# Kernel tuning notes

Measured on AMD Instinct MI355X. Metric: run time of the kernel, lower is better.

The kernel has to match this reference:

```python
"""One inference step of a two-layer hybrid streaming encoder trunk (Griffin-style gated parallel branches).

Each layer (pre-RMSNorm, plain residual adds):
  h = x + 1/2 * SwiGLU_1(RMSNorm(x))                               (macaron half-step FFN)
  n = RMSNorm(h); z = n @ W_in   (one combined projection, columns split among all mixers and gates)
    branch A: Conformer conv module  GLU -> causal depthwise conv (width 31) -> LayerNorm -> swish -> proj to D
    branch B: gMLP spatial gating    u * (W_s LN(v) + b), 128-position chunks, 4 groups, lower-triangular W_s -> proj to D
    branch C: multi-scale pooling    trailing means over 2/4/8/16 frames minus token -> per-group linear -> per-channel scale -> proj to D
    merge:   (g_A*y_A + g_B*y_B + g_C*y_C) @ W_out, g_* = sigmoid(n @ W_g + b_g) (per-channel, one per branch)
  h = h + 1/2 * SwiGLU_2(RMSNorm(h))
  h = h + sigmoid(RMSNorm(h) @ W_pg) * (p[i] @ W_pe)                 (per-layer input embedding)
Final RMSNorm.

Inputs:
  x_prompt (BATCH, SEQ, D_MODEL)            first frames of BATCH new streams, positions 0..SEQ-1
  x_sample (DEC_BATCH, DEC_SEQ, D_MODEL)    next frames of DEC_BATCH streams, positions PAST_LEN..PAST_LEN+DEC_SEQ-1
  p_prompt (DEPTH, BATCH, SEQ, 256), p_sample (DEPTH, DEC_BATCH, DEC_SEQ, 256)
  cache_conv (DEPTH, DEC_BATCH, 30, 512)    last 30 GLU-output rows feeding each layer's depthwise conv
  cache_pool (DEPTH, DEC_BATCH, 15, 512)    last 15 pooling-branch input rows
  weights stacked with a leading DEPTH axis (final_norm: (D_MODEL,))
Outputs (tuple):
  y_prompt        (BATCH, SEQ, D_MODEL)
  y_sample        (DEC_BATCH, DEC_SEQ, D_MODEL)
  conv_prompt     (DEPTH, BATCH, 30, 512)       conv buffer left by the prompt
  conv_sample     (DEPTH, DEC_BATCH, 30, 512)   updated conv buffer
  pool_prompt     (DEPTH, BATCH, 15, 512)
  pool_sample     (DEPTH, DEC_BATCH, 15, 512)
  sgu_v_prompt    (DEPTH, BATCH, 128, 512)      normalised v rows of the prompt's last 128-chunk
  sgu_v_sample    (DEPTH, DEC_BATCH, DEC_SEQ, 512)  normalised v rows of the new (open) 128-chunk
"""
import jax, jax.numpy as jnp
from jax import lax

D_MODEL = 1024
BATCH = 2
SEQ = 8192
DEPTH = 2
DEC_BATCH = 32
DEC_SEQ = 64
PAST_LEN = 2048

D_PLE = 256
D_FF = 2816
WA = 512
CONV_W = 31
CONV_HIST = CONV_W - 1
WB = 512
SGU_GROUPS = 4
SGU_CHUNK = 128
SGU_GC = WB // SGU_GROUPS
WC = 512
POOL_WINDOWS = (2, 4, 8, 16)
POOL_GROUPS = len(POOL_WINDOWS)
POOL_GC = WC // POOL_GROUPS
POOL_HIST = max(POOL_WINDOWS) - 1
N_BRANCH = 3
D_IN = 2 * WA + 2 * WB + WC + N_BRANCH * D_MODEL
EPS = 1e-6


def rmsnorm(x, g):
    x32 = x.astype(jnp.float32)
    y = x32 * lax.rsqrt(jnp.mean(x32 * x32, axis=-1, keepdims=True) + EPS)
    return (y * g.astype(jnp.float32)).astype(x.dtype)


def layernorm(x, g, b):
    x32 = x.astype(jnp.float32)
    mu = jnp.mean(x32, axis=-1, keepdims=True)
    xc = x32 - mu
    y = xc * lax.rsqrt(jnp.mean(xc * xc, axis=-1, keepdims=True) + EPS)
    return (y * g.astype(jnp.float32) + b.astype(jnp.float32)).astype(x.dtype)


def swiglu(x, w_gate, w_up, w_down):
    return (jax.nn.silu(x @ w_gate) * (x @ w_up)) @ w_down


def conv_module(a, b, hist, dw_w, dw_b, ln_g, ln_b, w_out):
    z = a * jax.nn.sigmoid(b)
    full = jnp.concatenate([hist.astype(z.dtype), z], axis=1)
    y = lax.conv_general_dilated(full, dw_w[:, None, :].astype(z.dtype), window_strides=(1,),
                                 padding='VALID', dimension_numbers=('NWC', 'WIO', 'NWC'),
                                 feature_group_count=WA) + dw_b
    y = jax.nn.silu(layernorm(y, ln_g, ln_b))
    return y @ w_out, full[:, -CONV_HIST:]


def spatial_gating(u, vn, w_s, b_s):
    B, S, _ = vn.shape
    n_chunks = -(-S // SGU_CHUNK)
    pad = n_chunks * SGU_CHUNK - S
    vp = jnp.pad(vn, ((0, 0), (0, pad), (0, 0))).reshape(B, n_chunks, SGU_CHUNK, SGU_GROUPS, SGU_GC)
    mask = jnp.tril(jnp.ones((SGU_CHUNK, SGU_CHUNK), dtype=bool))
    ws = jnp.where(mask[None], w_s, jnp.zeros_like(w_s))
    s = jnp.einsum('gij,bnjgc->bnigc', ws, vp) + b_s.T[None, None, :, :, None]
    s = s.reshape(B, n_chunks * SGU_CHUNK, WB)[:, :S]
    return u * s


def pool_mixer(c, hist, start, w_lin, scale, w_out):
    B, S, _ = c.shape
    full = jnp.concatenate([hist.astype(c.dtype), c], axis=1)
    cs = jnp.cumsum(full.astype(jnp.float32), axis=1)
    cs = jnp.concatenate([jnp.zeros((B, 1, WC), jnp.float32), cs], axis=1)
    pos = start + jnp.arange(S)
    means = []
    for g, w in enumerate(POOL_WINDOWS):
        cg = cs[..., g * POOL_GC:(g + 1) * POOL_GC]
        hi = cg[:, POOL_HIST + 1:POOL_HIST + 1 + S]
        lo = cg[:, POOL_HIST + 1 - w:POOL_HIST + 1 - w + S]
        cnt = jnp.minimum(pos + 1, w).astype(jnp.float32)[None, :, None]
        means.append((hi - lo) / cnt)
    mean = jnp.concatenate(means, axis=-1)
    d = (mean - c.astype(jnp.float32)).astype(c.dtype).reshape(B, S, POOL_GROUPS, POOL_GC)
    y = jnp.einsum('bsgc,gcd->bsgd', d, w_lin).reshape(B, S, WC) * scale
    return y @ w_out, full[:, -POOL_HIST:]


def layer(x, p, conv_hist, pool_hist, start, prm):
    h = x + 0.5 * swiglu(rmsnorm(x, prm['ffn1_norm']), prm['ffn1_w_gate'], prm['ffn1_w_up'], prm['ffn1_w_down'])
    n = rmsnorm(h, prm['mix_norm'])
    z = n @ prm['w_in']
    a, b, u, v, c, gl = jnp.split(z, [WA, 2 * WA, 2 * WA + WB, 2 * WA + 2 * WB, 2 * WA + 2 * WB + WC], axis=-1)
    gates = jax.nn.sigmoid(gl + prm['gate_b'])
    g_a, g_b, g_c = jnp.split(gates, N_BRANCH, axis=-1)
    y_a, conv_state = conv_module(a, b, conv_hist, prm['conv_dw_w'], prm['conv_dw_b'],
                                  prm['conv_ln_g'], prm['conv_ln_b'], prm['conv_w_out'])
    vn = layernorm(v, prm['sgu_ln_g'], prm['sgu_ln_b'])
    y_b = spatial_gating(u, vn, prm['sgu_w_s'], prm['sgu_b_s']) @ prm['sgu_w_out']
    y_c, pool_state = pool_mixer(c, pool_hist, start, prm['pool_w'], prm['pool_scale'], prm['pool_w_out'])
    h = h + (g_a * y_a + g_b * y_b + g_c * y_c) @ prm['w_out']
    h = h + 0.5 * swiglu(rmsnorm(h, prm['ffn2_norm']), prm['ffn2_w_gate'], prm['ffn2_w_up'], prm['ffn2_w_down'])
    h = h + jax.nn.sigmoid(rmsnorm(h, prm['pe_norm']) @ prm['pe_w_gate']) * (p @ prm['pe_w_proj'])
    S = x.shape[1]
    cur = ((S - 1) // SGU_CHUNK) * SGU_CHUNK
    return h, conv_state, pool_state, vn[:, cur:]


def setup_inputs(seed: int = 0) -> dict:
    key = jax.random.key(seed)
    ks = iter(jax.random.split(key, 48))
    L = DEPTH

    def nrm(shape, scale):
        return jax.random.normal(next(ks), shape, jnp.float32) * scale

    def gain(shape):
        return 1.0 + nrm(shape, 0.02)

    return {
        "x_prompt": nrm((BATCH, SEQ, D_MODEL), 1.0),
        "x_sample": nrm((DEC_BATCH, DEC_SEQ, D_MODEL), 1.0),
        "p_prompt": nrm((DEPTH, BATCH, SEQ, D_PLE), 1.0),
        "p_sample": nrm((DEPTH, DEC_BATCH, DEC_SEQ, D_PLE), 1.0),
        "cache_conv": nrm((DEPTH, DEC_BATCH, CONV_HIST, WA), 0.5),
        "cache_pool": nrm((DEPTH, DEC_BATCH, POOL_HIST, WC), 1.0),
        "ffn1_norm": gain((L, D_MODEL)),
        "ffn1_w_gate": nrm((L, D_MODEL, D_FF), D_MODEL ** -0.5),
        "ffn1_w_up": nrm((L, D_MODEL, D_FF), D_MODEL ** -0.5),
        "ffn1_w_down": nrm((L, D_FF, D_MODEL), D_FF ** -0.5),
        "mix_norm": gain((L, D_MODEL)),
        "w_in": nrm((L, D_MODEL, D_IN), D_MODEL ** -0.5),
        "gate_b": nrm((L, N_BRANCH * D_MODEL), 0.1),
        "conv_dw_w": nrm((L, CONV_W, WA), CONV_W ** -0.5),
        "conv_dw_b": nrm((L, WA), 0.02),
        "conv_ln_g": gain((L, WA)),
        "conv_ln_b": nrm((L, WA), 0.02),
        "conv_w_out": nrm((L, WA, D_MODEL), WA ** -0.5),
        "sgu_ln_g": gain((L, WB)),
        "sgu_ln_b": nrm((L, WB), 0.02),
        "sgu_w_s": nrm((L, SGU_GROUPS, SGU_CHUNK, SGU_CHUNK), SGU_CHUNK ** -0.5),
        "sgu_b_s": gain((L, SGU_GROUPS, SGU_CHUNK)),
        "sgu_w_out": nrm((L, WB, D_MODEL), WB ** -0.5),
        "pool_w": nrm((L, POOL_GROUPS, POOL_GC, POOL_GC), POOL_GC ** -0.5),
        "pool_scale": gain((L, WC)),
        "pool_w_out": nrm((L, WC, D_MODEL), WC ** -0.5),
        "w_out": nrm((L, D_MODEL, D_MODEL), D_MODEL ** -0.5),
        "ffn2_norm": gain((L, D_MODEL)),
        "ffn2_w_gate": nrm((L, D_MODEL, D_FF), D_MODEL ** -0.5),
        "ffn2_w_up": nrm((L, D_MODEL, D_FF), D_MODEL ** -0.5),
        "ffn2_w_down": nrm((L, D_FF, D_MODEL), D_FF ** -0.5),
        "pe_norm": gain((L, D_MODEL)),
        "pe_w_gate": nrm((L, D_MODEL, D_MODEL), D_MODEL ** -0.5),
        "pe_w_proj": nrm((L, D_PLE, D_MODEL), D_PLE ** -0.5),
        "final_norm": gain((D_MODEL,)),
    }


def reference(x_prompt, x_sample, p_prompt, p_sample, cache_conv, cache_pool,
              ffn1_norm, ffn1_w_gate, ffn1_w_up, ffn1_w_down, mix_norm, w_in, gate_b,
              conv_dw_w, conv_dw_b, conv_ln_g, conv_ln_b, conv_w_out,
              sgu_ln_g, sgu_ln_b, sgu_w_s, sgu_b_s, sgu_w_out,
              pool_w, pool_scale, pool_w_out, w_out,
              ffn2_norm, ffn2_w_gate, ffn2_w_up, ffn2_w_down,
              pe_norm, pe_w_gate, pe_w_proj, final_norm):
    bp = x_prompt.shape[0]
    conv_zero = jnp.zeros((bp, CONV_HIST, WA), x_prompt.dtype)
    pool_zero = jnp.zeros((bp, POOL_HIST, WC), x_prompt.dtype)
    hp, hs = x_prompt, x_sample
    conv_p, conv_s, pool_p, pool_s, v_p, v_s = [], [], [], [], [], []
    for i in range(DEPTH):
        prm = {
            'ffn1_norm': ffn1_norm[i], 'ffn1_w_gate': ffn1_w_gate[i], 'ffn1_w_up': ffn1_w_up[i],
            'ffn1_w_down': ffn1_w_down[i], 'mix_norm': mix_norm[i], 'w_in': w_in[i], 'gate_b': gate_b[i],
            'conv_dw_w': conv_dw_w[i], 'conv_dw_b': conv_dw_b[i], 'conv_ln_g': conv_ln_g[i],
            'conv_ln_b': conv_ln_b[i], 'conv_w_out': conv_w_out[i],
            'sgu_ln_g': sgu_ln_g[i], 'sgu_ln_b': sgu_ln_b[i], 'sgu_w_s': sgu_w_s[i], 'sgu_b_s': sgu_b_s[i],
            'sgu_w_out': sgu_w_out[i], 'pool_w': pool_w[i], 'pool_scale': pool_scale[i],
            'pool_w_out': pool_w_out[i], 'w_out': w_out[i],
            'ffn2_norm': ffn2_norm[i], 'ffn2_w_gate': ffn2_w_gate[i], 'ffn2_w_up': ffn2_w_up[i],
            'ffn2_w_down': ffn2_w_down[i], 'pe_norm': pe_norm[i], 'pe_w_gate': pe_w_gate[i],
            'pe_w_proj': pe_w_proj[i],
        }
        hp, cp, pp, vp = layer(hp, p_prompt[i], conv_zero, pool_zero, 0, prm)
        hs, cs, ps, vs = layer(hs, p_sample[i], cache_conv[i], cache_pool[i], PAST_LEN, prm)
        conv_p.append(cp); conv_s.append(cs); pool_p.append(pp); pool_s.append(ps)
        v_p.append(vp); v_s.append(vs)
    y_prompt = rmsnorm(hp, final_norm)
    y_sample = rmsnorm(hs, final_norm)
    return (y_prompt, y_sample, jnp.stack(conv_p), jnp.stack(conv_s), jnp.stack(pool_p),
            jnp.stack(pool_s), jnp.stack(v_p), jnp.stack(v_s))
```

## Files before the change

### kernel.hip

```cpp
#include <hip/hip_runtime.h>
#include <hip/hip_cooperative_groups.h>
#include <cstdio>
#include <cstdint>
namespace cg = cooperative_groups;

#ifndef MK_N_LAUNCHES
#define MK_N_LAUNCHES 1
#endif
#ifndef REP_MASK
#define REP_MASK 0u
#endif
#ifndef G_SP2
#define G_SP2 true
#endif
#ifndef G_ALIGN
#define G_ALIGN true
#endif

#define LAS __attribute__((address_space(3)))
typedef unsigned short bf16_t;
typedef short bf16x8 __attribute__((ext_vector_type(8)));
typedef float f32x4 __attribute__((ext_vector_type(4)));
typedef unsigned u32x4 __attribute__((ext_vector_type(4)));
typedef unsigned u32x2 __attribute__((ext_vector_type(2)));
// ... 269 lines not shown
            }
    }
};
struct EpiScale {
    bf16_t* O; int ldo; const float* scale;
    __device__ __forceinline__ void operator()(AccRef acc, const Unit& u, int wr, int wc, int fr, int fq) const {
        const int col0 = u.pn * 256 + EPI_COLW;
        f32x4 bv[2][2];
#pragma unroll
        for (int bj = 0; bj < 2; ++bj)
#pragma unroll
            for (int n = 0; n < 2; ++n) bv[bj][n] = *(const f32x4*)(scale + col0 + bj * HALF + n * 4);
#pragma unroll
        for (int ai = 0; ai < 2; ++ai)
#pragma unroll
            for (int m = 0; m < 4; ++m) {
                bf16_t* p = O + (size_t)EPI_ROW(u, ai, m) * ldo + col0;
#pragma unroll
                for (int bj = 0; bj < 2; ++bj) {
                    float h[8];
#pragma unroll
                    for (int n = 0; n < 2; ++n)
#pragma unroll
                        for (int j = 0; j < 4; ++j) h[n * 4 + j] = acc[ai][bj][m][n][j] * bv[bj][n][j];
                    *(u32x4*)(p + bj * HALF) = pack8(h);
                }
            }
    }
};
struct EpiRes {
    float* H; bf16_t* NBo; float* sso; float s, sw;
    __device__ __forceinline__ void operator()(AccRef acc, const Unit& u, int wr, int wc, int fr, int fq) const {
        const int col0 = u.pn * 256 + EPI_COLW;
#pragma unroll
        for (int ai = 0; ai < 2; ++ai)
#pragma unroll
            for (int m = 0; m < 4; ++m) {
                const int row = EPI_ROW(u, ai, m);
                float* p = H + (size_t)row * D + col0;
                float q = 0.f;
#pragma unroll
                for (int bj = 0; bj < 2; ++bj) {
                    float h[8];
#pragma unroll
                    for (int n = 0; n < 2; ++n) { f32x4* qp = (f32x4*)(p + bj * HALF + n * 4); f32x4 v = *qp; v += acc[ai][bj][m][n] * s; *qp = v;
#pragma unroll
                        for (int j = 0; j < 4; ++j) { h[n * 4 + j] = v[j]; q += v[j] * v[j]; } }
                    *(u32x4*)(NBo + (size_t)row * D + col0 + bj * HALF) = pack8(h);
                }
                q += __shfl_xor(q, 16); q += __shfl_xor(q, 32);
                if (fq == 0) atomicAdd(sso + row, q * sw);
            }
    }
};
struct EpiT {
    float* T;
    __device__ __forceinline__ void operator()(AccRef acc, const Unit& u, int wr, int wc, int fr, int fq) const {
        const int col0 = u.pn * 256 + EPI_COLW;
#pragma unroll
        for (int ai = 0; ai < 2; ++ai)
#pragma unroll
            for (int m = 0; m < 4; ++m) {
                float* p = T + (size_t)EPI_ROW(u, ai, m) * D + col0;
#pragma unroll
                for (int bj = 0; bj < 2; ++bj)
#pragma unroll
                    for (int n = 0; n < 2; ++n) *(f32x4*)(p + bj * HALF + n * 4) = acc[ai][bj][m][n];
            }
    }
};
struct EpiPE {
    float* H; const float* T; float s; const float* ss; bf16_t* NBo; float* sso;
    __device__ __forceinline__ void operator()(AccRef acc, const Unit& u, int wr, int wc, int fr, int fq) const {
        const int col0 = u.pn * 256 + EPI_COLW;
#pragma unroll
        for (int ai = 0; ai < 2; ++ai)
#pragma unroll
            for (int m = 0; m < 4; ++m) {
                const int row = EPI_ROW(u, ai, m); const float rs = EPI_RS(ss, row);
                const size_t off = (size_t)row * D + col0;
                float q = 0.f;
#pragma unroll
                for (int bj = 0; bj < 2; ++bj) {
                    float h[8];
#pragma unroll
                    for (int n = 0; n < 2; ++n) {
                        f32x4* qp = (f32x4*)(H + off + bj * HALF + n * 4); const f32x4 t = *(const f32x4*)(T + off + bj * HALF + n * 4); f32x4 v = *qp;
#pragma unroll
                        for (int j = 0; j < 4; ++j) { v[j] += s * sigmoidf_(rs * acc[ai][bj][m][n][j]) * t[j]; h[n * 4 + j] = v[j]; q += v[j] * v[j]; }
                        *qp = v;
                    }
                    *(u32x4*)(NBo + off + bj * HALF) = pack8(h);
                }
                q += __shfl_xor(q, 16); q += __shfl_xor(q, 32);
                if (fq == 0) atomicAdd(sso + row, q * s);
            }
    }
};
struct EpiMerge {
    const bf16_t* ZG; bf16_t* O;
    __device__ __forceinline__ void operator()(AccRef acc, const Unit& u, int wr, int wc, int fr, int fq) const {
        const int col0 = u.pn * 256 + EPI_COLW;
#pragma unroll
        for (int ai = 0; ai < 2; ++ai)
#pragma unroll
            for (int m = 0; m < 4; ++m) {
                const size_t row = (size_t)EPI_ROW(u, ai, m);
                const bf16_t* gp = ZG + row * ZGW + u.pass * 1024 + col0;
#pragma unroll
                for (int bj = 0; bj < 2; ++bj) {
                    float g0[8], f[8];
                    unpack8(*(const u32x4*)(gp + bj * HALF), g0);
                    if (u.pass < 2) {
                        float g1[8]; unpack8(*(const u32x4*)(gp + 1024 + bj * HALF), g1);
#pragma unroll
                        for (int e = 0; e < 8; ++e) f[e] = fmaxf(g0[e], 1e-30f) * __builtin_amdgcn_rcpf(fmaxf(g1[e], 1e-30f));
                    } else {
#pragma unroll
                        for (int e = 0; e < 8; ++e) f[e] = fmaxf(g0[e], 1e-30f);
                    }
#pragma unroll
                    for (int n = 0; n < 2; ++n)
#pragma unroll
                        for (int j = 0; j < 4; ++j) acc[ai][bj][m][n][j] *= f[n * 4 + j];
                    if (u.pass == 2) {
                        float h[8];
#pragma unroll
                        for (int n = 0; n < 2; ++n)
#pragma unroll
                            for (int j = 0; j < 4; ++j) h[n * 4 + j] = acc[ai][bj][m][n][j];
                        *(u32x4*)(O + row * D + col0 + bj * HALF) = pack8(h);
                    }
                }
            }
    }
};

struct EpiMergeWT {
    const bf16_t* ZG; bf16_t* O; unsigned* cntM; int samel2;
    __device__ __forceinline__ void operator()(AccRef acc, const Unit& u, int wr, int wc, int fr, int fq) const {
        const int col0 = u.pn * 256 + EPI_COLW;
        const __amdgpu_buffer_rsrc_t rm = __builtin_amdgcn_make_buffer_rsrc((void*)O, 0, (int)((size_t)18432 * D * 2), 0x00020000);
#pragma unroll
        for (int ai = 0; ai < 2; ++ai)
#pragma unroll
            for (int m = 0; m < 4; ++m) {
                const size_t row = (size_t)EPI_ROW(u, ai, m);
                const bf16_t* gp = ZG + row * ZGW + u.pass * 1024 + col0;
#pragma unroll
                for (int bj = 0; bj < 2; ++bj) {
                    float g0[8], f[8];
                    unpack8(*(const u32x4*)(gp + bj * HALF), g0);
                    if (u.pass < 2) {
                        float g1[8]; unpack8(*(const u32x4*)(gp + 1024 + bj * HALF), g1);
#pragma unroll
                        for (int e = 0; e < 8; ++e) f[e] = fmaxf(g0[e], 1e-30f) * __builtin_amdgcn_rcpf(fmaxf(g1[e], 1e-30f));
                    } else {
#pragma unroll
                        for (int e = 0; e < 8; ++e) f[e] = fmaxf(g0[e], 1e-30f);
                    }
#pragma unroll
                    for (int n = 0; n < 2; ++n)
#pragma unroll
                        for (int j = 0; j < 4; ++j) acc[ai][bj][m][n][j] *= f[n * 4 + j];
                    if (u.pass == 2) {
                        float h[8];
#pragma unroll
                        for (int n = 0; n < 2; ++n)
#pragma unroll
                            for (int j = 0; j < 4; ++j) h[n * 4 + j] = acc[ai][bj][m][n][j];
                        HANDOFF_STORE(pack8(h), rm, (unsigned)((row * D + col0 + bj * HALF) * 2), samel2);
                    }
// ... 73 lines not shown
    bf16x8 At[4][2], B0[2][2], B1[2][2];
#define FFN_K(u) ((u).kind == 0 ? K0 : ((u).kind == 1 ? K1 : K2))
#define FFN_UA(u) ((const char*)((u).kind == 0 ? fa.Agu : ((u).kind == 1 ? (const bf16_t*)fa.HID : fa.Ape)) + (size_t)(u).pm * (size_t)(256 * 2) * FFN_K(u))
#define FFN_UB(u) ((const char*)((u).kind == 0 ? fa.Bgu : ((u).kind == 1 ? fa.Bdn : fa.Bpe)) + (size_t)(u).pn * (size_t)(256 * 2) * FFN_K(u))
#define FFN_V(arr, u, i) ((u).kind == 0 ? arr[0][i] : ((u).kind == 1 ? arr[1][i] : arr[2][i]))
    for (;;) {
#pragma unroll
    for (int a = 0; a < 2; ++a)
#pragma unroll
        for (int b = 0; b < 2; ++b)
#pragma unroll
            for (int m = 0; m < 4; ++m)
#pragma unroll
                for (int n = 0; n < 2; ++n) acc[a][b][m][n] = (f32x4){0.f, 0.f, 0.f, 0.f};
    const char* cA = FFN_UA(cur); const char* cB = FFN_UB(cur);
    size_t chs = (size_t)HALF * 2 * FFN_K(cur);
    unsigned cvA0 = FFN_V(vA, cur, 0), cvA1 = FFN_V(vA, cur, 1), cvB0 = FFN_V(vB, cur, 0), cvB1 = FFN_V(vB, cur, 1);
    int nt = FFN_K(cur) / BK;
    FFN_READY(cur);
    PG8_STAGE(PG8_SB(0, 0), cB, cvB0, cvB1); PG8_STAGE(PG8_SB(0, 1), cB + chs, cvB0, cvB1); PG8_STAGE(PG8_SA(0, 0), cA, cvA0, cvA1); PG8_STAGE(PG8_SA(0, 1), cA + chs, cvA0, cvA1);
    if (wr == 1) PG8_BAR;
    PG8_WAIT_V(2); PG8_BAR;
    PG8_STAGE(PG8_SB(1, 0), cB + kstep, cvB0, cvB1); PG8_STAGE(PG8_SA(1, 0), cA + kstep, cvA0, cvA1); PG8_STAGE(PG8_SB(1, 1), cB + chs + kstep, cvB0, cvB1);
    PG8_WAIT_V(6); PG8_BAR;
    for (;;) {
        bool has_next = ffn_next(ui + 1, sG, sC, pe, nxt);
        if (has_next && nxt.kind != cur.kind) has_next = false;
        if (!has_next) nxt = cur;
        const char* nA = FFN_UA(nxt); const char* nB = FFN_UB(nxt);
        const size_t nhs = (size_t)HALF * 2 * FFN_K(nxt);
        const unsigned nvA0 = FFN_V(vA, nxt, 0), nvA1 = FFN_V(vA, nxt, 1), nvB0 = FFN_V(vB, nxt, 0), nvB1 = FFN_V(vB, nxt, 1);
#pragma unroll 1
        for (int t = 0; t < nt; t += 2) {
            const bool last = (t == nt - 2);
            const char* a1 = cA + (size_t)(t + 1) * kstep;
            const char* a2 = last ? nA : cA + (size_t)(t + 2) * kstep; const char* b2 = last ? nB : cB + (size_t)(t + 2) * kstep;
            const char* a3 = a2 + kstep; const char* b3 = b2 + kstep;
            const size_t hs2 = last ? nhs : chs;
            const unsigned sA0 = last ? nvA0 : cvA0, sA1 = last ? nvA1 : cvA1, sB0 = last ? nvB0 : cvB0, sB1 = last ? nvB1 : cvB1;
            if (last && has_next) FFN_READY(nxt);
            PG8_LDB(B0, 0, 0); PG8_LDB(B1, 0, 1); PG8_SCHED; PG8_LDA(At, 0, 0); PG8_STAGE(PG8_SA(1, 1), a1 + chs, cvA0, cvA1);
            PG8_WAIT_V(8); PG8_WAIT_L(0); PG8_BAR; PG8_MMA(0, 0, At, B0); PG8_MMA(0, 1, At, B1); PG8_BAR; PG8_SCHED;
            PG8_LDA(At, 0, 1); PG8_STAGE(PG8_SB(0, 0), b2, sB0, sB1); PG8_STAGE(PG8_SB(0, 1), b2 + hs2, sB0, sB1); PG8_STAGE(PG8_SA(0, 0), a2, sA0, sA1);
            PG8_WAIT_V(8); PG8_WAIT_L(0); PG8_BAR; PG8_MMA(1, 0, At, B0); PG8_MMA(1, 1, At, B1); PG8_BAR; PG8_SCHED;
            PG8_LDB(B0, 1, 0); PG8_LDB(B1, 1, 1); PG8_SCHED; PG8_LDA(At, 1, 0); PG8_STAGE(PG8_SA(0, 1), a2 + hs2, sA0, sA1);
            PG8_WAIT_V(8); PG8_WAIT_L(0); PG8_BAR; PG8_MMA(0, 0, At, B0); PG8_MMA(0, 1, At, B1); PG8_BAR; PG8_SCHED;
            PG8_LDA(At, 1, 1); PG8_STAGE(PG8_SB(1, 0), b3, sB0, sB1); PG8_STAGE(PG8_SB(1, 1), b3 + hs2, sB0, sB1); PG8_STAGE(PG8_SA(1, 0), a3, sA0, sA1);
            PG8_WAIT_V(8); PG8_WAIT_L(0); PG8_BAR; PG8_MMA(1, 0, At, B0); PG8_MMA(1, 1, At, B1); PG8_BAR; PG8_SCHED;
        }
        if (wr == 0) PG8_BAR;
        if (cur.kind == 0) {
            const bool samel2 = SAME_L2(lds);
            const __amdgpu_buffer_rsrc_t hrs = __builtin_amdgcn_make_buffer_rsrc((void*)fa.HID, 0, (int)((size_t)18432 * 2816 * 2), 0x00020000);
#pragma unroll
            for (int ai = 0; ai < 2; ++ai)
#pragma unroll
                for (int m = 0; m < 4; ++m) {
                    const int row = cur.pm * BM + ai * HALF + wr * 64 + m * 16 + fr; const float rs = EPI_RS(fa.ss_in, row);
                    typedef float f32x2 __attribute__((ext_vector_type(2)));
                    u32x4 hw;
#pragma unroll
                    for (int n = 0; n < 2; ++n)
#pragma unroll
                        for (int jp = 0; jp < 2; ++jp) {
                            f32x2 gv = {acc[ai][0][m][n][2 * jp], acc[ai][0][m][n][2 * jp + 1]}, uv = {acc[ai][1][m][n][2 * jp], acc[ai][1][m][n][2 * jp + 1]};
                            gv *= rs; uv *= rs;
                            const f32x2 ar = gv * (-1.4426950408889634f);
                            f32x2 ev; ev.x = __builtin_amdgcn_exp2f(ar.x); ev.y = __builtin_amdgcn_exp2f(ar.y);
                            const f32x2 dv = ev + 1.0f;
                            f32x2 rv; rv.x = __builtin_amdgcn_rcpf(dv.x); rv.y = __builtin_amdgcn_rcpf(dv.y);
                            const f32x2 hv = (gv * uv) * rv;
                            hw[n * 2 + jp] = cvt_pk_bf16(hv.x, hv.y);
                        }
                    HANDOFF_STORE(hw, hrs, (unsigned)(((size_t)row * 2816 + cur.pn * 128 + wc * 32 + fq * 8) * 2), samel2);
                }
            asm volatile("s_waitcnt vmcnt(0)" ::: "memory");
            if (lane == 0) (void)__hip_atomic_fetch_add(fa.cnt + 16 * cur.pm, 1u, __ATOMIC_RELAXED, __HIP_MEMORY_SCOPE_AGENT);
        } else if (cur.kind == 2) {
            const int col0 = cur.pn * 256 + wc * 32 + fq * 8;
#pragma unroll
            for (int ai = 0; ai < 2; ++ai)
#pragma unroll
                for (int m = 0; m < 4; ++m) {
                    float* p = fa.T + (size_t)(cur.pm * BM + ai * HALF + wr * 64 + m * 16 + fr) * D + col0;
#pragma unroll
                    for (int bj = 0; bj < 2; ++bj)
#pragma unroll
                        for (int n = 0; n < 2; ++n) *(f32x4*)(p + bj * HALF + n * 4) = acc[ai][bj][m][n];
                }
        } else {
            const int col0 = cur.pn * 256 + wc * 32 + fq * 8;
#pragma unroll
            for (int ai = 0; ai < 2; ++ai)
#pragma unroll
                for (int m = 0; m < 4; ++m) {
                    const int row = cur.pm * BM + ai * HALF + wr * 64 + m * 16 + fr;
                    float* p = fa.H + (size_t)row * D + col0;
                    const float* rp = fa.x0 ? (row < MP ? fa.x0 + (size_t)row * D : fa.x1 + (size_t)(row - MP) * D) + col0 : p;
                    float q = 0.f;
#pragma unroll
                    for (int bj = 0; bj < 2; ++bj) {
                        float h[8];
#pragma unroll
                        for (int n = 0; n < 2; ++n) { f32x4* qp = (f32x4*)(p + bj * HALF + n * 4); f32x4 v = *(const f32x4*)(rp + bj * HALF + n * 4); v += acc[ai][bj][m][n] * fa.s; *qp = v;
#pragma unroll
                            for (int j = 0; j < 4; ++j) { h[n * 4 + j] = v[j]; q += v[j] * v[j]; } }
                        *(u32x4*)(fa.NBo + (size_t)row * D + col0 + bj * HALF) = pack8(h);
                    }
                    q += __shfl_xor(q, 16); q += __shfl_xor(q, 32);
                    if (fq == 0) atomicAdd(fa.sso + row, q * fa.sw);
                }
        }
        if (!has_next) break;
#pragma unroll
        for (int a = 0; a < 2; ++a)
#pragma unroll
            for (int b = 0; b < 2; ++b)
#pragma unroll
                for (int m = 0; m < 4; ++m)
#pragma unroll
                    for (int n = 0; n < 2; ++n) acc[a][b][m][n] = (f32x4){0.f, 0.f, 0.f, 0.f};
        cur = nxt; cA = nA; cB = nB; chs = nhs; cvA0 = nvA0; cvA1 = nvA1; cvB0 = nvB0; cvB1 = nvB1; nt = FFN_K(cur) / BK; ++ui;
        if (wr == 1) PG8_BAR;
    }
    PG8_WAIT_V(0);
    PG8_BAR;
    ++ui; if (!ffn_next(ui, sG, sC, pe, cur)) break;
    }
#undef PG8_SA
#undef PG8_SB
#undef PG8_STAGE
#undef PG8_LDA
#undef PG8_LDB
#undef PG8_MMA
#undef PG8_WAIT_V
#undef PG8_WAIT_L
#undef PG8_BAR
#undef PG8_SCHED
#undef FFN_READY
#undef FFN_UA
#undef FFN_UB
#undef FFN_K
#undef FFN_V
}

constexpr int TAIL_MAXU = 8;
__device__ const unsigned short TAIL_SCHED[32][TAIL_MAXU] = {
    {0x100,0x20,0x44,0x62,0x7a,0x262,0x360,0xffff},
    {0x101,0x21,0x45,0x63,0x7b,0x263,0x361,0xffff},
    {0x110,0x22,0x46,0x64,0x230,0x320,0xffff,0xffff},
    {0x111,0x23,0x47,0x65,0x231,0x321,0xffff,0xffff},
    {0x0,0x28,0x202,0x86,0x280,0x380,0xffff,0xffff},
    {0x1,0x29,0x203,0x87,0x281,0x381,0xffff,0xffff},
    {0x2,0x2a,0x50,0x180,0x232,0x322,0xffff,0xffff},
    {0x3,0x2b,0x51,0x181,0x233,0x323,0xffff,0xffff},
    {0x4,0x140,0x48,0x66,0x80,0x270,0x362,0xffff},
    {0x5,0x141,0x49,0x67,0x81,0x271,0x363,0xffff},
    {0x6,0x30,0x52,0x220,0x282,0x382,0xffff,0xffff},
    {0x7,0x31,0x53,0x221,0x283,0x383,0xffff,0xffff},
    {0x8,0x32,0x54,0x222,0x302,0x370,0xffff,0xffff},
    {0x9,0x33,0x55,0x223,0x303,0x371,0xffff,0xffff},
    {0xa,0x34,0x56,0x70,0x240,0x330,0xffff,0xffff},
    {0xb,0x35,0x57,0x71,0x241,0x331,0xffff,0xffff},
    {0x120,0x24,0x4a,0x68,0x82,0x272,0x372,0xffff},
    {0x121,0x25,0x4b,0x69,0x83,0x273,0x373,0xffff},
    {0x10,0x36,0x58,0x72,0x242,0x332,0xffff,0xffff},
    {0x11,0x37,0x59,0x73,0x243,0x333,0xffff,0xffff},
    {0x12,0x38,0x5a,0x74,0x250,0x340,0xffff,0xffff},
    {0x13,0x39,0x5b,0x75,0x251,0x341,0xffff,0xffff},
    {0x14,0x3a,0x170,0x6a,0x84,0x300,0x350,0xffff},
    {0x15,0x3b,0x171,0x6b,0x85,0x301,0x351,0xffff},
// ... 174 lines not shown
#pragma unroll
            for (int ai = 0; ai < 2; ++ai)
#pragma unroll
                for (int m = 0; m < 4; ++m) {
                    const int row = cur.pm * BM + ai * HALF + wr * 64 + m * 16 + fr;
                    float* p = ta.H + (size_t)row * D + col0;
                    float q = 0.f;
#pragma unroll
                    for (int bj = 0; bj < 2; ++bj) {
                        float h[8];
#pragma unroll
                        for (int n = 0; n < 2; ++n) { f32x4* qp = (f32x4*)(p + bj * HALF + n * 4); f32x4 v = *qp; v += acc[ai][bj][m][n] * ta.s; *qp = v;
#pragma unroll
                            for (int j = 0; j < 4; ++j) { h[n * 4 + j] = v[j]; q += v[j] * v[j]; } }
                        *(u32x4*)(NBo + (size_t)row * D + col0 + bj * HALF) = pack8(h);
                    }
                    q += __shfl_xor(q, 16); q += __shfl_xor(q, 32);
                    if (fq == 0) atomicAdd(ta.sso + row, q * ta.s);
                    asm volatile("" ::: "memory");
                }
        }
        if (!has_next) break;
        {
#pragma unroll
        for (int a = 0; a < 2; ++a)
#pragma unroll
            for (int b = 0; b < 2; ++b)
#pragma unroll
                for (int m = 0; m < 4; ++m)
#pragma unroll
                    for (int n = 0; n < 2; ++n) acc[a][b][m][n] = (f32x4){0.f, 0.f, 0.f, 0.f};
        }
        ++ui;
        cur = nxt; cA = nA; cB = nB; chs = nhs; cvA0 = nvA0; cvA1 = nvA1; cvB0 = nvB0; cvB1 = nvB1; nt = TL_K(cur) / BK;
        if (wr == 1) PG8_BAR;
    }
    PG8_WAIT_V(0);
    PG8_BAR;
    if (!more) break;
    ++ui; tail_unit(ui, sG, sC, cur);
    }
#undef PG8_SA
#undef PG8_SB
#undef PG8_STAGE
#undef PG8_LDA
#undef PG8_LDB
#undef PG8_MMA
#undef PG8_WAIT_V
#undef PG8_WAIT_L
#undef PG8_BAR
#undef PG8_SCHED
#undef TL_DEP
#undef TL_READY
#undef TL_K
#undef TL_ABASE
#undef TL_BBASE
#undef TL_UA
#undef TL_UB
}
}

struct Args { const float* in[35]; float* out; unsigned char* ws; int ph_lo, ph_hi; };
static_assert(sizeof(Args) == 35 * 8 + 8 + 8 + 8, "Args has no padding");

typedef const Args __attribute__((address_space(4)))* ArgsP;
__device__ __forceinline__ ArgsP get_args() { ArgsP p = (ArgsP)__builtin_amdgcn_kernarg_segment_ptr(); asm volatile("" : "+s"(p)); return p; }
struct Ctx {
    LAS unsigned char* lds;
    int tid, lane, wave, gw, nW, bx, gx;
    float* H; float* SS; bf16_t* W; bf16_t* PB; bf16_t* NB; bf16_t* NB2; unsigned char* BIG; bf16_t* XA; bf16_t* XB; bf16_t* XD; bf16_t* XC;
};

__device__ __forceinline__ const float* x_row(ArgsP a, int r) { return r < MP ? a->in[0] + (size_t)r * D : a->in[1] + (size_t)(r - MP) * D; }
__device__ __forceinline__ const float* p_row(const float* pp, const float* ps, int L, int r) { return r < MP ? pp + ((size_t)L * MP + r) * DPLE : ps + ((size_t)L * MS + (r - MP)) * DPLE; }

template <int MODE>
__device__ __forceinline__ void norm_phase(const Ctx& c, const float* gain) {
    const int lane = c.lane;
    ArgsP ap = get_args();
    if (MODE == 0) { for (size_t i = (size_t)c.bx * 512 + c.tid; i < (size_t)8 * M; i += (size_t)c.gx * 512) c.SS[M + i] = 0.f; }
    f32x4 gv[4];
#pragma unroll
    for (int i = 0; i < 4; ++i) gv[i] = (MODE == 2) ? *(const f32x4*)(gain + i * 256 + lane * 4) : (f32x4){1.f, 1.f, 1.f, 1.f};
    for (int r0 = c.gw; r0 < M; r0 += 3 * c.nW) {
        f32x4 v[3][4]; float ss[3]; float rsv[3];
#pragma unroll
        for (int k = 0; k < 3; ++k) {
            const int r = r0 + k * c.nW; ss[k] = 0.f; rsv[k] = 0.f;
            if (r < M) {
                const float* src = (MODE == 0) ? x_row(ap, r) : c.H + (size_t)r * D;
#pragma unroll
                for (int i = 0; i < 4; ++i) v[k][i] = *(const f32x4*)(src + i * 256 + lane * 4);
                if (MODE == 2) rsv[k] = c.SS[(size_t)8 * M + r];
            } else {
#pragma unroll
                for (int i = 0; i < 4; ++i) v[k][i] = (f32x4){0.f, 0.f, 0.f, 0.f};
            }
        }
#pragma unroll
        for (int k = 0; k < 3; ++k) {
            const int r = r0 + k * c.nW;
            if (r < M) {
                if (MODE == 0) {
#pragma unroll
                    for (int i = 0; i < 4; ++i) ss[k] += v[k][i][0] * v[k][i][0] + v[k][i][1] * v[k][i][1] + v[k][i][2] * v[k][i][2] + v[k][i][3] * v[k][i][3];
                    ss[k] = wave_sum(ss[k]);
                    if (lane == 0) c.SS[r] = ss[k];
#pragma unroll
                    for (int i = 0; i < 4; ++i) {
                        u32x2 w; w.x = cvt_pk_bf16(v[k][i][0], v[k][i][1]); w.y = cvt_pk_bf16(v[k][i][2], v[k][i][3]); *(u32x2*)(c.NB2 + (size_t)r * D + i * 256 + lane * 4) = w;
                    }
                } else {
                    const float rs = __builtin_amdgcn_rsqf(rsv[k] * (1.0f / D) + EPS);
#pragma unroll
                    for (int i = 0; i < 4; ++i) *(f32x4*)(c.H + (size_t)r * D + i * 256 + lane * 4) = v[k][i] * rs * gv[i];
                }
            }
        }
    }
}

__device__ __forceinline__ void prep_phase(const Ctx& c, int L, int it_lo, int it_hi, int b0, int bstride, bool do_tables) {
    ArgsP a = get_args();
    LAS unsigned* Tw = (LAS unsigned*)c.lds;
    const int tid = c.tid, lane = c.lane, wave = c.wave;
    if (b0 >= 0) for (int it = it_lo + b0; it < it_hi; it += bstride) {
        int r = it; const float* s0; const float* s1; const float* gain = nullptr; int ld, K, c0, c1, t, kc; size_t dsto;
        if (r < 352) { t = r >> 4; kc = r & 15; s0 = a->in[7] + (size_t)L * D * FF; s1 = a->in[8] + (size_t)L * D * FF; gain = a->in[6] + L * D; ld = FF; K = D; c0 = c1 = t * 128; dsto = W_GU1; }
        else if ((r -= 352) < 176) { t = r / 44; kc = r - t * 44; s0 = s1 = a->in[9] + (size_t)L * FF * D; ld = D; K = FF; c0 = t * 256; c1 = c0 + 128; dsto = W_D1; }
        else if ((r -= 176) < 160) { t = r >> 4; kc = r & 15; s0 = s1 = a->in[11] + (size_t)L * D * 5632; gain = a->in[10] + L * D; ld = 5632; K = D;
            if (t < 4) { c0 = t * 128; c1 = 512 + t * 128; } else { c0 = t * 256; c1 = c0 + 128; } dsto = W_IM; }
        else if ((r -= 160) < 192) { t = r >> 4; kc = r & 15; s0 = s1 = a->in[11] + (size_t)L * D * 5632; gain = a->in[10] + L * D; ld = 5632; K = D; c0 = 2560 + t * 256; c1 = c0 + 128; dsto = W_IG; }
        else if ((r -= 192) < 32) { t = r >> 3; kc = r & 7; s0 = s1 = a->in[17] + (size_t)L * 512 * D; ld = D; K = 512; c0 = t * 256; c1 = c0 + 128; dsto = W_CA; }
        else if ((r -= 32) < 32) { t = r >> 3; kc = r & 7; s0 = s1 = a->in[22] + (size_t)L * 512 * D; ld = D; K = 512; c0 = t * 256; c1 = c0 + 128; dsto = W_SB; }
        else if ((r -= 32) < 32) { t = r >> 3; kc = r & 7; s0 = s1 = a->in[25] + (size_t)L * 512 * D; ld = D; K = 512; c0 = t * 256; c1 = c0 + 128; dsto = W_PC; }
        else if ((r -= 32) < 64) { t = r >> 4; kc = r & 15; s0 = s1 = a->in[26] + (size_t)L * D * D; ld = D; K = D; c0 = t * 256; c1 = c0 + 128; dsto = W_O; }
        else if ((r -= 64) < 352) { t = r >> 4; kc = r & 15; s0 = a->in[28] + (size_t)L * D * FF; s1 = a->in[29] + (size_t)L * D * FF; gain = a->in[27] + L * D; ld = FF; K = D; c0 = c1 = t * 128; dsto = W_GU2; }
        else if ((r -= 352) < 176) { t = r / 44; kc = r - t * 44; s0 = s1 = a->in[30] + (size_t)L * FF * D; ld = D; K = FF; c0 = t * 256; c1 = c0 + 128; dsto = W_D2; }
        else if ((r -= 176) < 64) { t = r >> 4; kc = r & 15; s0 = s1 = a->in[32] + (size_t)L * D * D; gain = a->in[31] + L * D; ld = D; K = D; c0 = t * 256; c1 = c0 + 128; dsto = W_PG; }
        else { r -= 64; t = r >> 2; kc = r & 3; s0 = s1 = a->in[33] + (size_t)L * DPLE * D; ld = D; K = DPLE; c0 = t * 256; c1 = c0 + 128; dsto = W_PE; }
        const int k0 = kc * 64, d0 = t * 256;
        {
            const int hf = lane >> 5, c4 = (lane & 31) * 4;
            const float* sp = (hf ? s1 + c1 : s0 + c0) + (size_t)(k0 + wave * 8) * ld + c4;
            f32x4 v[8];
#pragma unroll
            for (int rr = 0; rr < 8; ++rr) v[rr] = *(const f32x4*)(sp + (size_t)rr * ld);
            if (gain) {
#pragma unroll
                for (int rr = 0; rr < 8; ++rr) v[rr] *= gain[k0 + wave * 8 + rr];
            }
            const int nb = hf * 128 + c4;
#pragma unroll
            for (int p = 0; p < 4; ++p)
#pragma unroll
                for (int i = 0; i < 4; ++i) Tw[(nb + i) * 33 + wave * 4 + p] = cvt_pk_bf16(v[2 * p][i], v[2 * p + 1][i]);
        }
        __syncthreads();
        bf16_t* dst = c.W + dsto;
        {
            const int n = tid >> 1, hk = tid & 1;
            bf16_t* dp = dst + (size_t)(d0 + n) * K + k0 + 32 * hk;
#pragma unroll
            for (int jq = 0; jq < 4; ++jq) {
                u32x4 w; w.x = Tw[n * 33 + 16 * hk + 4 * jq]; w.y = Tw[n * 33 + 16 * hk + 4 * jq + 1]; w.z = Tw[n * 33 + 16 * hk + 4 * jq + 2]; w.w = Tw[n * 33 + 16 * hk + 4 * jq + 3];
                *(u32x4*)(dp + 8 * jq) = w;
            }
        }
        __syncthreads();
    }
    if (!do_tables) return;
    if (b0 < 0) return;
    const size_t gtid = (size_t)b0 * 512 + tid, gstride = (size_t)bstride * 512;
    const float* pw = a->in[23] + (size_t)L * 4 * 128 * 128;
    for (size_t i = gtid; i < 512 * 512; i += gstride) { const int n = (int)(i >> 9), k = (int)(i & 511);
        c.W[W_PBD + i] = ((n >> 7) == (k >> 7)) ? f2bf(pw[((size_t)(n >> 7) * 128 + (k & 127)) * 128 + (n & 127)]) : (bf16_t)0; }
    const float* wsrc = a->in[20] + (size_t)L * 4 * 128 * 128;
    for (size_t i = gtid; i < 65536; i += gstride) { const int ii = (int)((i >> 7) & 127), jj = (int)(i & 127); c.W[W_WS + i] = (jj <= ii) ? f2bf(wsrc[i]) : (bf16_t)0; }
    const float* pp = a->in[2]; const float* ps = a->in[3];
    for (size_t i = gtid; i < (size_t)M * 64; i += gstride) { const int r = (int)(i >> 6), c4 = (int)(i & 63);
        const f32x4 v = *(const f32x4*)(p_row(pp, ps, L, r) + c4 * 4); u32x2 w; w.x = cvt_pk_bf16(v[0], v[1]); w.y = cvt_pk_bf16(v[2], v[3]); *(u32x2*)(c.PB + (size_t)r * DPLE + c4 * 4) = w; }
}

__device__ __forceinline__ void load_bf8(const bf16_t* p, float (&x)[8]) { unpack8(*(const u32x4*)p, x); }

#ifndef MIX_REP_SKIP
#define MIX_REP_SKIP 0
#endif
__device__ __forceinline__ void mix_phase(const Ctx& c, int L, int qsel) {
    const int skip = (qsel & 1) ? MIX_REP_SKIP : 0;
    ArgsP a = get_args();
    const bf16_t* ZM = (const bf16_t*)c.BIG;
    const int tid = c.tid, lane = c.lane, wave = c.wave, fr = lane & 15, fq = lane >> 4;
    float* out = a->out;
    unsigned* qctr = (unsigned*)(a->ws + WS_BAR) + 4096 + 128 * qsel;
    volatile LAS unsigned* qslot = (volatile LAS unsigned*)(c.lds + 65536);
    if (!(skip & 1)) for (int b = c.bx; b < 160; b += c.gx) {
        const int row0 = b < 128 ? b * 128 : MP + (b - 128) * 64, R = b < 128 ? 128 : 64;
        LAS unsigned char* vnT = c.lds;
        const float* lg = a->in[18] + L * 512; const float* lb = a->in[19] + L * 512;
// ... 443 lines not shown
```

Before: 2.565 ms.

## Store PLE projection intermediate as bf16 and simplify norm phase row loop

The per-layer-embedding projection result T is now written as packed bf16 instead of fp32, and the gating epilogue reads and unpacks it from bf16. This halves the traffic for that intermediate on both the write and the read side, at the cost of some precision in the gate multiplier. The norm phase also drops its 3-row software-prefetch batching in favour of a simple one-row-per-iteration loop, which lowers register pressure but exposes less memory-level parallelism.

```diff
diff --git a/kernel.hip b/kernel.hip
--- a/kernel.hip
+++ b/kernel.hip
@@ -375,12 +375,13 @@
                 float q = 0.f;
 #pragma unroll
                 for (int bj = 0; bj < 2; ++bj) {
-                    float h[8];
+                    float h[8], t8[8];
+                    unpack8(*(const u32x4*)((const bf16_t*)T + off + bj * HALF), t8);
 #pragma unroll
                     for (int n = 0; n < 2; ++n) {
-                        f32x4* qp = (f32x4*)(H + off + bj * HALF + n * 4); const f32x4 t = *(const f32x4*)(T + off + bj * HALF + n * 4); f32x4 v = *qp;
-#pragma unroll
-                        for (int j = 0; j < 4; ++j) { v[j] += s * sigmoidf_(rs * acc[ai][bj][m][n][j]) * t[j]; h[n * 4 + j] = v[j]; q += v[j] * v[j]; }
+                        f32x4* qp = (f32x4*)(H + off + bj * HALF + n * 4); f32x4 v = *qp;
+#pragma unroll
+                        for (int j = 0; j < 4; ++j) { v[j] += s * sigmoidf_(rs * acc[ai][bj][m][n][j]) * t8[n * 4 + j]; h[n * 4 + j] = v[j]; q += v[j] * v[j]; }
                         *qp = v;
                     }
                     *(u32x4*)(NBo + off + bj * HALF) = pack8(h);
@@ -620,11 +621,16 @@
             for (int ai = 0; ai < 2; ++ai)
 #pragma unroll
                 for (int m = 0; m < 4; ++m) {
-                    float* p = fa.T + (size_t)(cur.pm * BM + ai * HALF + wr * 64 + m * 16 + fr) * D + col0;
-#pragma unroll
-                    for (int bj = 0; bj < 2; ++bj)
-#pragma unroll
-                        for (int n = 0; n < 2; ++n) *(f32x4*)(p + bj * HALF + n * 4) = acc[ai][bj][m][n];
+                    bf16_t* p = (bf16_t*)fa.T + (size_t)(cur.pm * BM + ai * HALF + wr * 64 + m * 16 + fr) * D + col0;
+#pragma unroll
+                    for (int bj = 0; bj < 2; ++bj) {
+                        float h[8];
+#pragma unroll
+                        for (int n = 0; n < 2; ++n)
+#pragma unroll
+                            for (int j = 0; j < 4; ++j) h[n * 4 + j] = acc[ai][bj][m][n][j];
+                        *(u32x4*)(p + bj * HALF) = pack8(h);
+                    }
                 }
         } else {
             const int col0 = cur.pn * 256 + wc * 32 + fq * 8;
@@ -965,40 +971,22 @@
     f32x4 gv[4];
 #pragma unroll
     for (int i = 0; i < 4; ++i) gv[i] = (MODE == 2) ? *(const f32x4*)(gain + i * 256 + lane * 4) : (f32x4){1.f, 1.f, 1.f, 1.f};
-    for (int r0 = c.gw; r0 < M; r0 += 3 * c.nW) {
-        f32x4 v[3][4]; float ss[3]; float rsv[3];
-#pragma unroll
-        for (int k = 0; k < 3; ++k) {
-            const int r = r0 + k * c.nW; ss[k] = 0.f; rsv[k] = 0.f;
-            if (r < M) {
-                const float* src = (MODE == 0) ? x_row(ap, r) : c.H + (size_t)r * D;
-#pragma unroll
-                for (int i = 0; i < 4; ++i) v[k][i] = *(const f32x4*)(src + i * 256 + lane * 4);
-                if (MODE == 2) rsv[k] = c.SS[(size_t)8 * M + r];
-            } else {
-#pragma unroll
-                for (int i = 0; i < 4; ++i) v[k][i] = (f32x4){0.f, 0.f, 0.f, 0.f};
-            }
-        }
-#pragma unroll
-        for (int k = 0; k < 3; ++k) {
-            const int r = r0 + k * c.nW;
-            if (r < M) {
-                if (MODE == 0) {
-#pragma unroll
-                    for (int i = 0; i < 4; ++i) ss[k] += v[k][i][0] * v[k][i][0] + v[k][i][1] * v[k][i][1] + v[k][i][2] * v[k][i][2] + v[k][i][3] * v[k][i][3];
-                    ss[k] = wave_sum(ss[k]);
-                    if (lane == 0) c.SS[r] = ss[k];
-#pragma unroll
-                    for (int i = 0; i < 4; ++i) {
-                        u32x2 w; w.x = cvt_pk_bf16(v[k][i][0], v[k][i][1]); w.y = cvt_pk_bf16(v[k][i][2], v[k][i][3]); *(u32x2*)(c.NB2 + (size_t)r * D + i * 256 + lane * 4) = w;
-                    }
-                } else {
-                    const float rs = __builtin_amdgcn_rsqf(rsv[k] * (1.0f / D) + EPS);
-#pragma unroll
-                    for (int i = 0; i < 4; ++i) *(f32x4*)(c.H + (size_t)r * D + i * 256 + lane * 4) = v[k][i] * rs * gv[i];
-                }
-            }
+    for (int r = c.gw; r < M; r += c.nW) {
+        const float* src = (MODE == 0) ? x_row(ap, r) : c.H + (size_t)r * D;
+        f32x4 v[4]; float ss = 0.f;
+#pragma unroll
+        for (int i = 0; i < 4; ++i) { v[i] = *(const f32x4*)(src + i * 256 + lane * 4); ss += v[i][0] * v[i][0] + v[i][1] * v[i][1] + v[i][2] * v[i][2] + v[i][3] * v[i][3]; }
+        if (MODE == 0) {
+            ss = wave_sum(ss);
+            if (lane == 0) c.SS[r] = ss;
+#pragma unroll
+            for (int i = 0; i < 4; ++i) {
+                u32x2 w; w.x = cvt_pk_bf16(v[i][0], v[i][1]); w.y = cvt_pk_bf16(v[i][2], v[i][3]); *(u32x2*)(c.NB2 + (size_t)r * D + i * 256 + lane * 4) = w;
+            }
+        } else {
+            const float rs = __builtin_amdgcn_rsqf(c.SS[(size_t)8 * M + r] * (1.0f / D) + EPS);
+#pragma unroll
+            for (int i = 0; i < 4; ++i) *(f32x4*)(c.H + (size_t)r * D + i * 256 + lane * 4) = v[i] * rs * gv[i];
         }
     }
 }
```

Result: no change. 2.539 ms (-1.0%).
